# Kernel tuning notes

Measured on AMD Instinct MI355X. Metric: run time of the kernel, lower is better.

## Reference

```python
import jax
import jax.numpy as jnp
from jax import lax
import numpy as np

D_MODEL = 1024
BATCH = 4
SEQ = 4096
DEPTH = 4

GRID_W = 64
CTX_LEN = 256
M_HEADS = 4
M_HEAD_DIM = 256
M_WIDTH = M_HEADS * M_HEAD_DIM
M_CHUNK = 64
M_CONV = 3
A_HEADS = 8
A_NOPE = 128
A_ROPE = 64
A_VDIM = 128
A_QRANK = 384
A_KVRANK = 256
A_QBLOCK = 128
AXIS_ROT = A_ROPE // 2
ROPE_THETA = 10000.0
D_FF = 2816
N_BRANCH = 2
N_MOD = 9
EPS = 1e-6

IN_GROUPS = (('m_q', M_WIDTH), ('m_k', M_WIDTH), ('m_v', M_WIDTH), ('m_o', M_WIDTH), ('m_gate', 4 * M_HEADS), ('a_cq', A_QRANK), ('a_ckv', A_KVRANK), ('a_kr', A_ROPE), ('br_gate', N_BRANCH * D_MODEL))
IN_WIDTH = 4 * M_WIDTH + 4 * M_HEADS + A_QRANK + A_KVRANK + A_ROPE + N_BRANCH * D_MODEL
ALL_GROUPS = ('m_q', 'm_k', 'm_v', 'm_o', 'm_gate', 'a_cq', 'a_ckv', 'a_kr', 'br_gate')
CTX_KV_GROUPS = ('m_k', 'm_v', 'm_gate', 'a_ckv', 'a_kr')


def _rmsnorm(x, g):
    xf = x.astype(jnp.float32)
    y = xf * lax.rsqrt(jnp.mean(xf * xf, axis=-1, keepdims=True) + EPS)
    return (y * g.astype(jnp.float32)).astype(x.dtype)


def _modulate(h, shift, scale):
    return h * (1 + scale) + shift


def _swiglu(h, w_up, w_dn):
    a, b = jnp.split(h @ w_up, 2, axis=-1)
    return (jax.nn.silu(a) * b) @ w_dn


def _short_conv(x, w):
    pad = M_CONV // 2
    T = x.shape[1]
    xp = jnp.pad(x, ((0, 0), (pad, pad), (0, 0)))
    return sum(xp[:, i:i + T] * w[i] for i in range(M_CONV))


def _project(h, w_in, names):
    sizes = dict(IN_GROUPS)
    offs, o = {}, 0
    for name, n in IN_GROUPS:
        offs[name] = o
        o += n
    w = w_in if names == ALL_GROUPS else jnp.concatenate([w_in[:, offs[k]:offs[k] + sizes[k]] for k in names], axis=1)
    z = h @ w
    cuts = np.cumsum([sizes[k] for k in names])[:-1].tolist()
    return dict(zip(names, jnp.split(z, cuts, axis=-1)))


def _rope_tables(row, col):
    inv = ROPE_THETA ** (-jnp.arange(0, AXIS_ROT, 2, dtype=jnp.float32) / AXIS_ROT)
    ang = jnp.concatenate([row[:, None] * inv, col[:, None] * inv], axis=-1)
    return jnp.cos(ang), jnp.sin(ang)


def _rope(x, cos, sin):
    xr = x.astype(jnp.float32).reshape(*x.shape[:-1], A_ROPE // 2, 2)
    x1, x2 = xr[..., 0], xr[..., 1]
    c, s = cos[:, None, :], sin[:, None, :]
    out = jnp.stack([x1 * c - x2 * s, x1 * s + x2 * c], axis=-1)
    return out.reshape(x.shape).astype(x.dtype)


def _mlstm_kvg(z, p):
    B, T = z['m_k'].shape[:2]
    k = jax.nn.silu(_short_conv(z['m_k'], p['w_conv'][:, M_WIDTH:])).reshape(B, T, M_HEADS, M_HEAD_DIM)
    v = z['m_v'].reshape(B, T, M_HEADS, M_HEAD_DIM)
    g = (z['m_gate'] + p['b_gate']).reshape(B, T, 2, 2, M_HEADS)
    return k, v, g


def _mlstm_q(z, p):
    B, T = z['m_q'].shape[:2]
    q = jax.nn.silu(_short_conv(z['m_q'], p['w_conv'][:, :M_WIDTH])) * (M_HEAD_DIM ** -0.5)
    return q.reshape(B, T, M_HEADS, M_HEAD_DIM)


def _mlstm_scan(k, v, ig, fg, state, q=None):
    B, T, H, dh = k.shape
    nc = T // M_CHUNK

    def chunks(a):
        a = a.astype(jnp.float32).reshape(B, nc, M_CHUNK, H, *a.shape[3:])
        return jnp.moveaxis(a, (1, 3), (0, 2))

    xs = (chunks(k), chunks(v), chunks(ig), chunks(jax.nn.log_sigmoid(fg.astype(jnp.float32))))
    if q is not None:
        xs = xs + (chunks(q),)
    tri = jnp.tril(jnp.ones((M_CHUNK, M_CHUNK), dtype=bool))

    def body(carry, xc):
        C, n, m = carry
        kc, vc, ic, lc = xc[:4]
        b = jnp.cumsum(lc, axis=-1)
        bL = b[..., -1]
        end_log = bL[..., None] - b + ic
        m_new = jnp.maximum(bL + m, jnp.max(end_log, axis=-1))
        a_state = jnp.exp(bL + m - m_new)
        w_end = jnp.exp(end_log - m_new[..., None])
        C_new = a_state[..., None, None] * C + jnp.einsum('bhs,bhsk,bhsv->bhkv', w_end, kc, vc)
        n_new = a_state[..., None] * n + jnp.einsum('bhs,bhsk->bhk', w_end, kc)
        new = (C_new, n_new, m_new)
        if q is None:
            return new, None
        qc = xc[4]
        dlog = jnp.where(tri, b[..., :, None] - b[..., None, :] + ic[..., None, :], -jnp.inf)
        inter = b + m[..., None]
        mj = jnp.maximum(inter, jnp.max(dlog, axis=-1))
        s = jnp.einsum('bhjd,bhsd->bhjs', qc, kc) * jnp.exp(dlog - mj[..., None])
        e_inter = jnp.exp(inter - mj)
        num = s @ vc + e_inter[..., None] * (qc @ C)
        den = jnp.sum(s, axis=-1) + e_inter * jnp.einsum('bhjk,bhk->bhj', qc, n)
        h = num / jnp.maximum(jnp.abs(den), jnp.exp(-mj))[..., None]
        return new, h

    state, hs = lax.scan(body, state, xs)
    if q is None:
        return state, None
    return state, jnp.moveaxis(hs, (0, 2), (1, 3)).reshape(B, T, H, dh)


def _identity(a):
    return a


def _flip(a):
    return a[:, ::-1]


def _mlstm_out(h, z, p):
    B, T = h.shape[:2]
    hn = _rmsnorm(h, p['g_mh'].reshape(M_HEADS, M_HEAD_DIM)).astype(z['m_o'].dtype).reshape(B, T, M_WIDTH)
    return jax.nn.sigmoid(z['m_o']) * hn


def _mla_kv(z, p, cos, sin):
    B, T = z['a_ckv'].shape[:2]
    kv = (_rmsnorm(z['a_ckv'], p['g_kva']) @ p['w_ukv']).reshape(B, T, A_HEADS, A_NOPE + A_VDIM)
    k_nope, v = kv[..., :A_NOPE], kv[..., A_NOPE:]
    k_rope = z['a_kr'][:, :, None, :]
    if cos is not None:
        k_rope = _rope(k_rope, cos, sin)
    k = jnp.concatenate([k_nope, jnp.broadcast_to(k_rope, (B, T, A_HEADS, A_ROPE))], axis=-1)
    return k, v


def _mla_q(z, p, cos, sin):
    B, T = z['a_cq'].shape[:2]
    q = (_rmsnorm(z['a_cq'], p['g_qa']) @ p['w_uq']).reshape(B, T, A_HEADS, A_NOPE + A_ROPE)
    q_nope, q_rope = q[..., :A_NOPE], q[..., A_NOPE:]
    if cos is not None:
        q_rope = _rope(q_rope, cos, sin)
    return jnp.concatenate([q_nope, q_rope], axis=-1)


def _attend(q, k, v):
    B, T, H, dqk = q.shape
    blk = min(A_QBLOCK, T)
    nb = T // blk
    scale = dqk ** -0.5
    qb = jnp.moveaxis(q.reshape(B, nb, blk, H, dqk), 1, 0)

    def one(qi):
        s = jnp.einsum('bqhd,bkhd->bhqk', qi, k).astype(jnp.float32) * scale
        pr = jax.nn.softmax(s, axis=-1).astype(v.dtype)
        return jnp.einsum('bhqk,bkhd->bqhd', pr, v)

    o = lax.map(one, qb)
    return jnp.moveaxis(o, 0, 1).reshape(B, T, H * v.shape[-1])


def _merge(hm, ha, z, p):
    g_m, g_a = jnp.split(jax.nn.sigmoid(z['br_gate']), N_BRANCH, axis=-1)
    return (g_m * (hm @ p['w_bm']) + g_a * (ha @ p['w_ba'])) @ p['w_out']


def _token_mix(hc, hx, p, cos, sin, ctx_out):
    zc = _project(hc, p['w_in'], ALL_GROUPS if ctx_out else CTX_KV_GROUPS)
    zx = _project(hx, p['w_in'], ALL_GROUPS)
    B = hx.shape[0]
    kc, vc, gc = _mlstm_kvg(zc, p)
    kx, vx, gx = _mlstm_kvg(zx, p)
    qc = _mlstm_q(zc, p) if ctx_out else None
    qx = _mlstm_q(zx, p)
    state0 = (jnp.zeros((B, M_HEADS, M_HEAD_DIM, M_HEAD_DIM), jnp.float32), jnp.zeros((B, M_HEADS, M_HEAD_DIM), jnp.float32), jnp.zeros((B, M_HEADS), jnp.float32))
    h_ctx, h_lat = 0.0, 0.0
    for d in range(2):
        f = _identity if d == 0 else _flip
        st_c, hcd = _mlstm_scan(f(kc), f(vc), f(gc[:, :, d, 0]), f(gc[:, :, d, 1]), state0, None if qc is None else f(qc))
        _, hxd = _mlstm_scan(f(kx), f(vx), f(gx[:, :, d, 0]), f(gx[:, :, d, 1]), st_c, f(qx))
        h_lat = h_lat + f(hxd)
        if ctx_out:
            h_ctx = h_ctx + f(hcd)
    k_c, v_c = _mla_kv(zc, p, None, None)
    k_x, v_x = _mla_kv(zx, p, cos, sin)
    a_lat = _attend(_mla_q(zx, p, cos, sin), jnp.concatenate([k_c, k_x], axis=1), jnp.concatenate([v_c, v_x], axis=1))
    y_lat = _merge(_mlstm_out(h_lat, zx, p), a_lat, zx, p)
    if not ctx_out:
        return None, y_lat
    a_ctx = _attend(_mla_q(zc, p, None, None), k_c, v_c)
    y_ctx = _merge(_mlstm_out(h_ctx, zc, p), a_ctx, zc, p)
    return y_ctx, y_lat


def setup_inputs(seed: int = 0) -> dict:
    key = jax.random.key(seed)
    ks = jax.random.split(key, 32)
    L, D = DEPTH, D_MODEL

    def nrm(k, shape, s):
        return s * jax.random.normal(k, shape, jnp.float32)

    def gain(k, shape):
        return 1.0 + 0.05 * jax.random.normal(k, shape, jnp.float32)

    ib = nrm(ks[20], (L, 2, M_HEADS), 0.1)
    fb = 3.0 + 3.0 * jax.random.uniform(ks[21], (L, 2, M_HEADS), jnp.float32)
    b_gate = jnp.stack([ib, fb], axis=2).reshape(L, 4 * M_HEADS)
    return {
        'x': nrm(ks[0], (BATCH, SEQ, D), 1.0),
        'c': nrm(ks[1], (BATCH, D), 1.0),
        'ctx': nrm(ks[2], (BATCH, CTX_LEN, D), 1.0),
        'c_ctx': nrm(ks[3], (D,), 1.0),
        'w_ada': nrm(ks[4], (L, D, N_MOD * D), 0.5 * D ** -0.5),
        'b_ada': nrm(ks[5], (L, N_MOD * D), 0.02),
        'g_n1': gain(ks[6], (L, D)),
        'g_n2': gain(ks[7], (L, D)),
        'g_n3': gain(ks[8], (L, D)),
        'w_ff1_up': nrm(ks[9], (L, D, 2 * D_FF), D ** -0.5),
        'w_ff1_dn': nrm(ks[10], (L, D_FF, D), D_FF ** -0.5),
        'w_ff2_up': nrm(ks[11], (L, D, 2 * D_FF), D ** -0.5),
        'w_ff2_dn': nrm(ks[12], (L, D_FF, D), D_FF ** -0.5),
        'w_in': nrm(ks[13], (L, D, IN_WIDTH), D ** -0.5),
        'b_gate': b_gate,
        'w_conv': nrm(ks[14], (L, M_CONV, 2 * M_WIDTH), M_CONV ** -0.5),
        'g_mh': gain(ks[15], (L, M_WIDTH)),
        'g_qa': gain(ks[16], (L, A_QRANK)),
        'g_kva': gain(ks[17], (L, A_KVRANK)),
        'w_uq': nrm(ks[18], (L, A_QRANK, A_HEADS * (A_NOPE + A_ROPE)), A_QRANK ** -0.5),
        'w_ukv': nrm(ks[19], (L, A_KVRANK, A_HEADS * (A_NOPE + A_VDIM)), A_KVRANK ** -0.5),
        'w_bm': nrm(ks[22], (L, M_WIDTH, D), M_WIDTH ** -0.5),
        'w_ba': nrm(ks[23], (L, A_HEADS * A_VDIM, D), (A_HEADS * A_VDIM) ** -0.5),
        'w_out': nrm(ks[24], (L, D, D), D ** -0.5),
        'g_final': gain(ks[25], (D,)),
    }


def reference(x, c, ctx, c_ctx, w_ada, b_ada, g_n1, g_n2, g_n3, w_ff1_up, w_ff1_dn, w_ff2_up, w_ff2_dn, w_in, b_gate, w_conv, g_mh, g_qa, g_kva, w_uq, w_ukv, w_bm, w_ba, w_out, g_final):
    S = x.shape[1]
# ... rest of the reference not shown
```

## Files before the change

### kernel.hip

```cpp
#include <hip/hip_runtime.h>
#include <hip/hip_cooperative_groups.h>
#include <cstdio>
namespace cg = cooperative_groups;

#ifndef DUP_MASK
#define DUP_MASK 0
#endif
#ifndef ONE_LAUNCH
#define ONE_LAUNCH 1
#endif

typedef unsigned short u16;
typedef __attribute__((ext_vector_type(8))) short bf16x8;
typedef __attribute__((ext_vector_type(4))) short s16x4;
typedef __attribute__((ext_vector_type(4))) float f32x4;
typedef __attribute__((ext_vector_type(16))) float f32x16;
typedef __attribute__((ext_vector_type(4))) _Float16 h16x4;
typedef __attribute__((ext_vector_type(4))) unsigned u32x4;
#define DI __device__ __forceinline__
#define MFMA16(a, b, c) __builtin_amdgcn_mfma_f32_16x16x32_bf16((a), (b), (c), 0, 0, 0)
#define MFMA32(a, b, c) __builtin_amdgcn_mfma_f32_32x32x16_bf16((a), (b), (c), 0, 0, 0)

constexpr int D = 1024, NB = 4, SEQ = 4096, NL = 4, CTX = 256;
constexpr int RL = NB * SEQ;
constexpr int RC = NB * CTX;
constexpr int R = RL + RC;
constexpr int DFF = 2816, INW = 6864, ZW = 6912, NMOD = 9;
constexpr float EPS = 1e-6f;
constexpr int NCH = 68;
constexpr int MT = R / 128;

constexpr size_t al(size_t x) { return (x + 255) & ~(size_t)255; }
constexpr size_t OFF_XC = 0;
constexpr size_t OFF_MODS = al(OFF_XC + (size_t)RC * D * 4);
constexpr size_t OFF_ROPE = al(OFF_MODS + (size_t)NL * 5 * NMOD * D * 4);
constexpr size_t OFF_G = al(OFF_ROPE + (size_t)SEQ * 32 * 8);
constexpr size_t OFF_CTR = al(OFF_G + (size_t)32 * NCH * 512 * 4);
constexpr size_t OFF_BAR = al(OFF_CTR + 8 * 16 * 4);
constexpr size_t OFF_WB = al(OFF_BAR + 3456 * 4);
constexpr size_t WB_UP1 = 0;
constexpr size_t WB_DN1 = WB_UP1 + (size_t)2 * DFF * D;
constexpr size_t WB_UP2 = WB_DN1 + (size_t)D * DFF;
constexpr size_t WB_DN2 = WB_UP2 + (size_t)2 * DFF * D;
constexpr size_t WB_IN = WB_DN2 + (size_t)D * DFF;
constexpr size_t WB_UQ = WB_IN + (size_t)ZW * D;
constexpr size_t WB_UKV = WB_UQ + (size_t)1536 * 384;
constexpr size_t WB_BM = WB_UKV + (size_t)2048 * 256;
constexpr size_t WB_BA = WB_BM + (size_t)D * D;
constexpr size_t WB_OUT = WB_BA + (size_t)D * D;
constexpr size_t WB_END = WB_OUT + (size_t)D * D;
constexpr size_t OFF_AN = al(OFF_WB + 2 * WB_END * 2);
constexpr size_t OFF_H = al(OFF_AN + (size_t)R * D * 2);
constexpr size_t OFF_ZQ = al(OFF_H + (size_t)R * DFF * 2);
constexpr size_t OFF_ZK = al(OFF_ZQ + (size_t)R * D * 2);
constexpr size_t OFF_ZV = al(OFF_ZK + (size_t)R * D * 2);
constexpr size_t OFF_ZO = al(OFF_ZV + (size_t)R * D * 2);
constexpr size_t OFF_ZCQ = al(OFF_ZO + (size_t)R * D * 2);
constexpr size_t OFF_ZCKV = al(OFF_ZCQ + (size_t)R * 384 * 2);
constexpr size_t OFF_ZKR = al(OFF_ZCKV + (size_t)R * 256 * 2);
constexpr size_t OFF_ZG = al(OFF_ZKR + (size_t)R * 64 * 2);
constexpr size_t OFF_ZBR = al(OFF_ZG + (size_t)R * 16 * 4);
constexpr size_t OFF_KC = al(OFF_ZBR + (size_t)R * 2048 * 2);
constexpr size_t OFF_KV = al(OFF_KC + (size_t)R * D * 2);
constexpr size_t OFF_CQN = al(OFF_KV + (size_t)R * 2048 * 2);
constexpr size_t OFF_CKVN = al(OFF_CQN + (size_t)R * 384 * 2);
constexpr size_t OFF_KROPE = al(OFF_CKVN + (size_t)R * 256 * 2);
constexpr size_t WS_END = al(OFF_KROPE + (size_t)R * 64 * 2);

constexpr int SMEM_BYTES = 76800;
constexpr int NPH_LAYER = 15;
constexpr int NPH = NL * NPH_LAYER + 1;

struct Params {
  const float *x, *c, *ctx, *c_ctx, *w_ada, *b_ada, *g_n1, *g_n2, *g_n3, *w_ff1_up, *w_ff1_dn, *w_ff2_up, *w_ff2_dn,
      *w_in, *b_gate, *w_conv, *g_mh, *g_qa, *g_kva, *w_uq, *w_ukv, *w_bm, *w_ba, *w_out, *g_final;
  float* out;
  char* ws;
  int ph_lo, ph_hi;
};

DI float bf2f(u16 u) { return __uint_as_float(((unsigned)u) << 16); }
DI u16 f2bf(float x) { return __builtin_bit_cast(u16, (__bf16)x); }
DI unsigned pk2(float a, float b) { return (unsigned)f2bf(a) | ((unsigned)f2bf(b) << 16); }
DI float siluf(float x) { return x / (1.f + __expf(-x)); }
DI float sigmf(float x) { return 1.f / (1.f + __expf(-x)); }
DI float wave_sum(float v) {
#pragma unroll
  for (int o = 32; o > 0; o >>= 1) v += __shfl_xor(v, o);
  return v;
}
DI float wave_max(float v) {
#pragma unroll
  for (int o = 32; o > 0; o >>= 1) v = fmaxf(v, __shfl_xor(v, o));
  return v;
}
DI int tidx() { int t = threadIdx.x; asm volatile("" : "+v"(t)); return t; }
DI unsigned bko(unsigned r, unsigned k, unsigned nkt) { return ((r >> 7) * nkt + (k >> 6)) * 8192u + ((r & 127u) << 6) + (k & 63u); }
DI float* xptr(const Params& p, int r) { return r < RL ? p.out + (size_t)r * D : (float*)(p.ws + OFF_XC) + (size_t)(r - RL) * D; }
DI int modrow(int r) { return r < RL ? (r >> 12) : 4; }
DI bf16x8 tr8(const char* lo, const char* hi) {
  s16x4 a = __builtin_amdgcn_ds_read_tr16_b64_v4i16((s16x4 __attribute__((address_space(3)))*)(lo));
  s16x4 b = __builtin_amdgcn_ds_read_tr16_b64_v4i16((s16x4 __attribute__((address_space(3)))*)(hi));
  return __builtin_shufflevector(a, b, 0, 1, 2, 3, 4, 5, 6, 7);
}


#define XB_TMO      128
#define XB_XCNT(j)  (256  + 64 * (j))
#define XB_XSUB(j)  (1280 + 64 * (j))
#define XB_XGEN(j)  (2304 + 64 * (j))
#define XB_TOP      3328
#define XB_TOPGEN   3392
#define XCD_BAR_WORDS 3456
#define XB_SPIN_CAP (1u << 22)
#define LAS __attribute__((address_space(3)))
DI unsigned xb_ld(unsigned* p) { return __hip_atomic_load(p, __ATOMIC_RELAXED, __HIP_MEMORY_SCOPE_AGENT); }
DI unsigned xb_add(unsigned* p, unsigned v) { return __hip_atomic_fetch_add(p, v, __ATOMIC_RELAXED, __HIP_MEMORY_SCOPE_AGENT); }
DI unsigned xb_xcc_id() { return (unsigned)__builtin_amdgcn_s_getreg((3 << 11) | 20) & 0xFu; }
#define XB_SPIN(cond, bar) do { unsigned _sp = 0; while (cond) { __builtin_amdgcn_s_sleep(1); \
    if ((++_sp & 255u) == 0u) { if (xb_ld(&(bar)[XB_TMO])) break; if (_sp > XB_SPIN_CAP) { atomicAdd(&(bar)[XB_TMO], 1u); break; } } } } while (0)
struct XcdBarrier { unsigned* bar; unsigned x; volatile LAS unsigned* st; };
DI XcdBarrier xcd_barrier_post(unsigned* bar, volatile LAS unsigned* st) {
  XcdBarrier b; b.bar = bar; b.x = xb_xcc_id(); b.st = st;
  if (threadIdx.x == 0) (void)xb_add(&bar[XB_XCNT(b.x)], 1u);
  return b;
}
DI void xcd_barrier_complete(unsigned* bar, unsigned x, unsigned& nloc, unsigned& nx) {
  const unsigned G = gridDim.x * gridDim.y * gridDim.z;
  unsigned sum, cnt, mine, sp = 0u;
  for (;;) {
    sum = 0u; cnt = 0u; mine = 0u;
#pragma unroll
    for (unsigned j = 0; j < 16; ++j) { const unsigned c = xb_ld(&bar[XB_XCNT(j)]); sum += c; cnt += (c > 0u) ? 1u : 0u; mine = (j == x) ? c : mine; }
    if (sum == G) break;
    __builtin_amdgcn_s_sleep(1);
    if ((++sp & 255u) == 0u) { if (xb_ld(&bar[XB_TMO])) break; if (sp > XB_SPIN_CAP) { atomicAdd(&bar[XB_TMO], 1u); break; } }
  }
  nloc = mine > 0u ? mine : 1u; nx = cnt > 0u ? cnt : 1u;
}
DI void xcd_barrier(const XcdBarrier& b) {
  asm volatile("s_waitcnt vmcnt(0)" ::: "memory");
  __syncthreads();
  if (threadIdx.x == 0) {
    unsigned* bar = b.bar;
    __builtin_amdgcn_s_waitcnt(0);
    unsigned nloc = b.st[0], nx = b.st[1];
    if (nloc == 0u) { xcd_barrier_complete(bar, b.x, nloc, nx); b.st[0] = nloc; b.st[1] = nx; }
    const unsigned old = xb_add(&bar[XB_XSUB(b.x)], 1u);
    const unsigned gen = old / nloc;
    if (old + 1u == (gen + 1u) * nloc) {
// ... 281 lines not shown
      for (int n = 0; n < 2; ++n) {
        float o[4];
#pragma unroll
        for (int r = 0; r < 4; ++r) o[r] = siluf(acc[m][n][r]) * acc[m][n + 2][r];
        uint2 v; v.x = pk2(o[0], o[1]); v.y = pk2(o[2], o[3]);
        *(uint2*)(smem + (wr * 64 + 16 * m + fr) * ST16 + (wc * 32 + 16 * n + 4 * fq) * 2) = v;
      }
    __syncthreads();
    const unsigned rbase = mt * 128, cbase = nt * 64;
#pragma unroll
    for (int i = 0; i < 4; ++i) {
      const unsigned id = tid + 256 * i, row = id >> 3, ch = id & 7;
      const uint4 v = *(const uint4*)(smem + row * ST16 + ch * 16);
      *(uint4*)(h + bko(rbase + row, cbase + ch * 8, DFF / 64)) = v;
    }
    __syncthreads();
  }
}

DI void phase_gemm_resid(const Params& p, int mtn, const u16* a, int K, const u16* wt, const float* mods_l, int gate_idx, float coef, char* smem, int bid, int nb) {
  constexpr int NTN = D / 128;
  G_DECL;
  { int tile = vbid(bid, nb); if (tile < mtn * NTN) { int mt, nt; tile_of(tile, NTN, mt, nt); gemm_prefetch(G_ARGS, a, K, wt, K, mt * 128, nt * 128); } }
  for (int tile = vbid(bid, nb); tile < mtn * NTN; tile += nb) {
    int mt, nt; tile_of(tile, NTN, mt, nt);
    f32x4 acc[4][4]; ZERO_ACC(acc);
    gemm_mainloop(G_ARGS, a, K, wt, K, K / 64, mt * 128, nt * 128, acc, smem);
    if (tile + nb < mtn * NTN) { int mt2, nt2; tile_of(tile + nb, NTN, mt2, nt2); gemm_prefetch(G_ARGS, a, K, wt, K, mt2 * 128, nt2 * 128); }
    const int tid = tidx(), lane = tid & 63, wid = tid >> 6, wr = wid >> 1, wc = wid & 1, fr = lane & 15, fq = lane >> 4;
    stage_f32(acc, smem, wr, wc, fr, fq);
    __syncthreads();
    const int r0 = mt * 128;
    const float* md = mods_l + (size_t)modrow(r0) * (NMOD * D) + gate_idx * D + nt * 128;
    float* xb = xptr(p, r0) + nt * 128;
    const unsigned ch = tid & 31;
    const float4 g4 = *(const float4*)(md + ch * 4);
#pragma unroll 4
    for (int i = 0; i < 16; ++i) {
      const unsigned row = (tid >> 5) + 8 * i;
      const float4 v = *(const float4*)(smem + row * ST32 + ch * 16);
      float4* xp = (float4*)(xb + row * (unsigned)D + ch * 4);
      float4 x = *xp;
      x.x += coef * g4.x * v.x; x.y += coef * g4.y * v.y; x.z += coef * g4.z * v.z; x.w += coef * g4.w * v.w;
      *xp = x;
    }
    __syncthreads();
  }
}

DI void phase_inproj(const Params& p, int l, const u16* an, const u16* wt, char* smem, int bid, int nb) {
  constexpr int NTN = ZW / 128;
  char* ws = p.ws;
  G_DECL;
  { int tile = vbid(bid, nb); if (tile < MT * NTN) { int mt, nt; tile_of(tile, NTN, mt, nt); gemm_prefetch(G_ARGS, an, D, wt, D, mt * 128, nt * 128); } }
  for (int tile = vbid(bid, nb); tile < MT * NTN; tile += nb) {
    int mt, nt; tile_of(tile, NTN, mt, nt);
    f32x4 acc[4][4]; ZERO_ACC(acc);
    gemm_mainloop(G_ARGS, an, D, wt, D, D / 64, mt * 128, nt * 128, acc, smem);
    if (tile + nb < MT * NTN) { int mt2, nt2; tile_of(tile + nb, NTN, mt2, nt2); gemm_prefetch(G_ARGS, an, D, wt, D, mt2 * 128, nt2 * 128); }
    const int tid = tidx(), lane = tid & 63, wid = tid >> 6, wr = wid >> 1, wc = wid & 1, fr = lane & 15, fq = lane >> 4;
    if (nt == 37) {
      if (wc == 0) {
        u16* zkr = (u16*)(ws + OFF_ZKR);
#pragma unroll
        for (int m = 0; m < 4; ++m)
#pragma unroll
          for (int n = 0; n < 4; ++n) {
            const unsigned row = mt * 128 + wr * 64 + 16 * m + fr;
            uint2 v; v.x = pk2(acc[m][n][0], acc[m][n][1]); v.y = pk2(acc[m][n][2], acc[m][n][3]);
            *(uint2*)(zkr + row * 64u + 16 * n + 4 * fq) = v;
          }
      } else {
        float* zg = (float*)(ws + OFF_ZG);
        const float4 b4 = *(const float4*)(p.b_gate + l * 16 + 4 * fq);
#pragma unroll
        for (int m = 0; m < 4; ++m) {
          const unsigned row = mt * 128 + wr * 64 + 16 * m + fr;
          float4 v; v.x = acc[m][0][0] + b4.x; v.y = acc[m][0][1] + b4.y; v.z = acc[m][0][2] + b4.z; v.w = acc[m][0][3] + b4.w;
          *(float4*)(zg + row * 16u + 4 * fq) = v;
        }
      }
      continue;
    }
    stage_bf16(acc, smem, wr, wc, fr, fq);
    __syncthreads();
    const int c = nt * 128;
    u16* dst; unsigned ld, c0;
    if (c < 4096) { dst = (u16*)(ws + OFF_ZQ) + (size_t)(c >> 10) * R * D; ld = D; c0 = c & 1023; }
    else if (c < 4480) { dst = (u16*)(ws + OFF_ZCQ); ld = 384; c0 = c - 4096; }
    else if (c < 4736) { dst = (u16*)(ws + OFF_ZCKV); ld = 256; c0 = c - 4480; }
    else { dst = (u16*)(ws + OFF_ZBR); ld = 2048; c0 = c - 4864; }
    const unsigned rbase = mt * 128;
#pragma unroll
    for (int i = 0; i < 8; ++i) {
      const unsigned id = tid + 256 * i, row = id >> 4, ch = id & 15;
      const uint4 v = *(const uint4*)(smem + row * ST16 + ch * 16);
      *(uint4*)(dst + (rbase + row) * ld + c0 + ch * 8) = v;
    }
    __syncthreads();
  }
}

DI void phase_prep(const Params& p, int l, int bid, int nb) {
  const int tid_ = tidx(), lane = tid_ & 63, wid = tid_ >> 6;
  char* ws = p.ws;
  const u16* zq = (const u16*)(ws + OFF_ZQ); const u16* zk = (const u16*)(ws + OFF_ZK);
  u16* qc = (u16*)(ws + OFF_AN); u16* kc = (u16*)(ws + OFF_KC);
  const float* wcv = p.w_conv + (size_t)l * 3 * 2048;
  const float2* tab = (const float2*)(ws + OFF_ROPE);
  for (int r = bid * 4 + wid; r < R; r += nb * 4) {
    int t, T;
    if (r < RL) { t = r & 4095; T = SEQ; } else { t = (r - RL) & 255; T = CTX; }
    const bool hp = t > 0, hn = t < T - 1;
#pragma unroll
    for (int c4 = 0; c4 < 4; ++c4) {
      const int ch = c4 * 512 + lane * 8;
      const bool isq = ch < 1024;
      const u16* src = isq ? zq : zk;
      const int cc = isq ? ch : ch - 1024;
      const uint4 zero = make_uint4(0, 0, 0, 0);
      const uint4 vc = *(const uint4*)(src + (size_t)r * D + cc);
      const uint4 vp = hp ? *(const uint4*)(src + (size_t)(r - 1) * D + cc) : zero;
      const uint4 vn = hn ? *(const uint4*)(src + (size_t)(r + 1) * D + cc) : zero;
      const unsigned pc[4] = {vc.x, vc.y, vc.z, vc.w}, pp[4] = {vp.x, vp.y, vp.z, vp.w}, pn[4] = {vn.x, vn.y, vn.z, vn.w};
      float o[8];
#pragma unroll
      for (int e = 0; e < 8; ++e) {
        const int sh = (e & 1) * 16;
        const float xc = bf2f((u16)(pc[e >> 1] >> sh)), xp = bf2f((u16)(pp[e >> 1] >> sh)), xn = bf2f((u16)(pn[e >> 1] >> sh));
        const float w0 = wcv[ch + e], w1 = wcv[2048 + ch + e], w2 = wcv[4096 + ch + e];
        float y = siluf(xp * w0 + xc * w1 + xn * w2);
        o[e] = isq ? y * 0.0625f : y;
      }
      uint4 ov; ov.x = pk2(o[0], o[1]); ov.y = pk2(o[2], o[3]); ov.z = pk2(o[4], o[5]); ov.w = pk2(o[6], o[7]);
      *(uint4*)((isq ? qc : kc) + (size_t)r * D + cc) = ov;
    }
    {
      const u16* z = (const u16*)(ws + OFF_ZCQ) + (size_t)r * 384;
      float v[6]; float ss = 0.f;
#pragma unroll
      for (int i = 0; i < 6; ++i) { v[i] = bf2f(z[lane + 64 * i]); ss += v[i] * v[i]; }
      ss = wave_sum(ss);
      const float rstd = rsqrtf(ss * (1.f / 384.f) + EPS);
      u16* o = (u16*)(ws + OFF_CQN);
#pragma unroll
      for (int i = 0; i < 6; ++i) o[bko(r, lane + 64 * i, 6)] = f2bf(v[i] * rstd * p.g_qa[l * 384 + lane + 64 * i]);
    }
    {
      const u16* z = (const u16*)(ws + OFF_ZCKV) + (size_t)r * 256;
      float v[4]; float ss = 0.f;
#pragma unroll
      for (int i = 0; i < 4; ++i) { v[i] = bf2f(z[lane + 64 * i]); ss += v[i] * v[i]; }
      ss = wave_sum(ss);
      const float rstd = rsqrtf(ss * (1.f / 256.f) + EPS);
      u16* o = (u16*)(ws + OFF_CKVN);
#pragma unroll
      for (int i = 0; i < 4; ++i) o[bko(r, lane + 64 * i, 4)] = f2bf(v[i] * rstd * p.g_kva[l * 256 + lane + 64 * i]);
    }
    {
      const float v = bf2f(((const u16*)(ws + OFF_ZKR))[(size_t)r * 64 + lane]);
      const float pv = __shfl_xor(v, 1);
      float o = v;
      if (r < RL) {
        const float2 cs = tab[t * 32 + (lane >> 1)];
        o = (lane & 1) ? (pv * cs.y + v * cs.x) : (v * cs.x - pv * cs.y);
      }
      ((u16*)(ws + OFF_KROPE))[(size_t)r * 64 + lane] = f2bf(o);
    }
  }
  {
    const float* zg = (const float*)(ws + OFF_ZG);
    for (int item = bid * 4 + wid; item < 32 * NCH; item += nb * 4) {
      const int stream = item / NCH, n = item - stream * NCH;
      const int b = stream >> 3, hd = (stream >> 1) & 3, dir = stream & 1;
      int base, T, cc;
      if (n < 4) { base = RL + b * CTX; T = CTX; cc = n; } else { base = b * SEQ; T = SEQ; cc = n - 4; }
      const int pos = cc * 64 + lane;
      const int row = base + (dir ? T - 1 - pos : pos);
      const float ig = zg[(size_t)row * 16 + dir * 8 + hd];
      const float fg = zg[(size_t)row * 16 + dir * 8 + 4 + hd];
      const float lf = fminf(fg, 0.f) - log1pf(__expf(-fabsf(fg)));
      float bc = lf;
#pragma unroll
      for (int d = 1; d < 64; d <<= 1) { const float tt = __shfl_up(bc, d); if (lane >= d) bc += tt; }
      const float bL = __shfl(bc, 63);
      const float wv = ig - bc;
      float pm = wv;
#pragma unroll
      for (int d = 1; d < 64; d <<= 1) { const float tt = __shfl_up(pm, d); if (lane >= d) pm = fmaxf(pm, tt); }
      const float endl = bL + wv;
      const float me = wave_max(endl);
      float* g = (float*)(ws + OFF_G) + ((size_t)stream * NCH + n) * 512;
      g[lane] = bc; g[64 + lane] = wv; g[128 + lane] = pm; g[192 + lane] = endl;
      if (lane == 0) { g[256] = bL; g[257] = me; }
    }
  }
}

DI void phase_upproj(const Params& p, const u16* wb, char* smem, int bid, int nb) {
  char* ws = p.ws;
  const float2* tab = (const float2*)(ws + OFF_ROPE);
  u16* qa = (u16*)(ws + OFF_H);
  u16* kv = (u16*)(ws + OFF_KV);
  constexpr int NQ = 12, NKV = 16;
  const int total = MT * (NQ + NKV);
  G_DECL;
#define UP_PREFETCH(T) { const int t_ = (T); if (t_ < MT * NQ) { int m_, n_; tile_of(t_, NQ, m_, n_); gemm_prefetch(G_ARGS, (const u16*)(ws + OFF_CQN), 384, wb + WB_UQ, 384, m_ * 128, n_ * 128); } \
    else if (t_ < total) { int m_, n_; tile_of(t_ - MT * NQ, NKV, m_, n_); gemm_prefetch(G_ARGS, (const u16*)(ws + OFF_CKVN), 256, wb + WB_UKV, 256, m_ * 128, n_ * 128); } }
  for (int tile = vbid(bid, nb); tile < total; tile += nb) {
    const bool isq = tile < MT * NQ;
    int mt, nt;
    f32x4 acc[4][4]; ZERO_ACC(acc);
    UP_PREFETCH(tile)
    if (isq) { tile_of(tile, NQ, mt, nt); gemm_mainloop(G_ARGS, (const u16*)(ws + OFF_CQN), 384, wb + WB_UQ, 384, 6, mt * 128, nt * 128, acc, smem); }
    else { tile_of(tile - MT * NQ, NKV, mt, nt); gemm_mainloop(G_ARGS, (const u16*)(ws + OFF_CKVN), 256, wb + WB_UKV, 256, 4, mt * 128, nt * 128, acc, smem); }
    const int tid = tidx(), lane = tid & 63, wid = tid >> 6, wr = wid >> 1, wc = wid & 1, fr = lane & 15, fq = lane >> 4;
    stage_bf16(acc, smem, wr, wc, fr, fq);
    __syncthreads();
    const unsigned rbase = mt * 128;
    if (isq) {
#pragma unroll
      for (int i = 0; i < 8; ++i) {
        const unsigned id = tid + 256 * i, row = id >> 4, ch = id & 15;
        uint4 v = *(const uint4*)(smem + row * ST16 + ch * 16);
        const unsigned col = nt * 128 + ch * 8, d0 = col % 192u, grow = rbase + row;
        if (d0 >= 128u && grow < (unsigned)RL) {
          const float4* tp = (const float4*)(tab + (grow & 4095u) * 32u + ((d0 - 128u) >> 1));
          const float4 t0 = tp[0], t1 = tp[1];
          float x0, x1;
          x0 = bf2f((u16)(v.x & 0xffff)); x1 = bf2f((u16)(v.x >> 16)); v.x = pk2(x0 * t0.x - x1 * t0.y, x0 * t0.y + x1 * t0.x);
          x0 = bf2f((u16)(v.y & 0xffff)); x1 = bf2f((u16)(v.y >> 16)); v.y = pk2(x0 * t0.z - x1 * t0.w, x0 * t0.w + x1 * t0.z);
          x0 = bf2f((u16)(v.z & 0xffff)); x1 = bf2f((u16)(v.z >> 16)); v.z = pk2(x0 * t1.x - x1 * t1.y, x0 * t1.y + x1 * t1.x);
          x0 = bf2f((u16)(v.w & 0xffff)); x1 = bf2f((u16)(v.w >> 16)); v.w = pk2(x0 * t1.z - x1 * t1.w, x0 * t1.w + x1 * t1.z);
        }
        *(uint4*)(qa + grow * 1536u + col) = v;
      }
    } else {
#pragma unroll
      for (int i = 0; i < 8; ++i) {
        const unsigned id = tid + 256 * i, row = id >> 4, ch = id & 15;
        const uint4 v = *(const uint4*)(smem + row * ST16 + ch * 16);
        *(uint4*)(kv + (rbase + row) * 2048u + nt * 128 + ch * 8) = v;
      }
    }
    __syncthreads();
  }
#undef UP_PREFETCH
}

constexpr int AKS = 400;
constexpr int AVS = 320;
DI void attn_task(const Params& p, int b, int h, int qrow0, int nkt, bool with_latent, char* smem) {
  const int tid = tidx(), lane = tid & 63, wid = tid >> 6, l31 = lane & 31, h2 = lane >> 5;
  char* ws = p.ws;
  const u16* qa = (const u16*)(ws + OFF_H);
  const u16* kvb = (const u16*)(ws + OFF_KV);
  const u16* krp = (const u16*)(ws + OFF_KROPE);
  u16* ao = (u16*)(ws + OFF_H) + (size_t)R * 1536;
  char* Ks = smem; char* Vs = smem + 64 * AKS;
  bf16x8 qf[12];
  {
    const u16* qp = qa + (size_t)(qrow0 + wid * 32 + l31) * 1536 + h * 192 + h2 * 8;
#pragma unroll
    for (int st = 0; st < 12; ++st) qf[st] = *(const bf16x8*)(qp + st * 16);
  }
  uint4 kreg0, kreg1, kreg2, kreg3, kreg4, kreg5, vreg0, vreg1, vreg2, vreg3;
#define KEY_ROW(kt, i) ((kt) < 4 ? (RL + b * CTX + (kt) * 64 + (i)) : (b * SEQ + ((kt) - 4) * 64 + (i)))
#define ATT_KL(kt, i) { const int id = tid + 256 * i, row = id / 24, ch = id - row * 24; const int kr = KEY_ROW(kt, row); \
    const u16* src = ch < 16 ? (kvb + (size_t)kr * 2048 + h * 256 + ch * 8) : (krp + (size_t)kr * 64 + (ch - 16) * 8); kreg##i = *(const uint4*)src; }
#define ATT_VL(kt, i) { const int id = tid + 256 * i, row = id >> 4, ch = id & 15; const int kr = KEY_ROW(kt, row); \
    vreg##i = *(const uint4*)(kvb + (size_t)kr * 2048 + h * 256 + 128 + ch * 8); }
#define ATT_GLOADK(kt) ATT_KL(kt, 0) ATT_KL(kt, 1) ATT_KL(kt, 2) ATT_KL(kt, 3) ATT_KL(kt, 4) ATT_KL(kt, 5)
#define ATT_GLOADV(kt) ATT_VL(kt, 0) ATT_VL(kt, 1) ATT_VL(kt, 2) ATT_VL(kt, 3)
#define ATT_GLOAD(kt) ATT_GLOADK(kt) ATT_GLOADV(kt)
#define ATT_KS(i) { const int id = tid + 256 * i, row = id / 24, ch = id - row * 24; *(uint4*)(Ks + row * AKS + ch * 16) = kreg##i; }
#define ATT_VS(i) { const int id = tid + 256 * i, row = id >> 4, ch = id & 15; *(uint4*)(Vs + row * AVS + ch * 16) = vreg##i; }
#define ATT_SSTORE() ATT_KS(0) ATT_KS(1) ATT_KS(2) ATT_KS(3) ATT_KS(4) ATT_KS(5) ATT_VS(0) ATT_VS(1) ATT_VS(2) ATT_VS(3)
  f32x16 o[4];
#pragma unroll
  for (int n = 0; n < 4; ++n)
#pragma unroll
    for (int i = 0; i < 16; ++i) o[n][i] = 0.f;
  float mrun = -1e30f, lrun = 0.f;
  const float sc = 0.07216878364870322f * 1.4426950408889634f;
  const int i16 = lane & 15, tq = i16 >> 2, tp = i16 & 3, blk = (lane >> 4) & 1;
  ATT_GLOAD(0)
  __syncthreads();
  ATT_SSTORE()
  __syncthreads();
  for (int kt = 0; kt < nkt; ++kt) {
    if (kt + 1 < nkt) { ATT_GLOADK(kt + 1) }
    f32x16 s0, s1;
#pragma unroll
    for (int i = 0; i < 16; ++i) { s0[i] = 0.f; s1[i] = 0.f; }
#pragma unroll
    for (int st = 0; st < 12; ++st) {
      const bf16x8 a0 = *(const bf16x8*)(Ks + l31 * AKS + st * 32 + h2 * 16);
      const bf16x8 a1 = *(const bf16x8*)(Ks + (32 + l31) * AKS + st * 32 + h2 * 16);
      s0 = MFMA32(a0, qf[st], s0);
// ... 269 lines not shown
      const float o1 = sigmf(bf2f((u16)(z.x >> 16))) * v[1] * rstd * g4.y;
      const float o2 = sigmf(bf2f((u16)(z.y & 0xffff))) * v[2] * rstd * g4.z;
      const float o3 = sigmf(bf2f((u16)(z.y >> 16))) * v[3] * rstd * g4.w;
      uint2 o; o.x = pk2(o0, o1); o.y = pk2(o2, o3);
      *(uint2*)(hm + bko(r, hd * 256 + lane * 4, D / 64)) = o;
    }
  }
}

DI void phase_merge(const Params& p, const u16* wb, int mtn, char* smem, int bid, int nb) {
  constexpr int NTN = D / 128;
  char* ws = p.ws;
  const u16* hm = (const u16*)(ws + OFF_KC);
  const u16* ao = (const u16*)(ws + OFF_H) + (size_t)R * 1536;
  const u16* zbr = (const u16*)(ws + OFF_ZBR);
  u16* tt = (u16*)(ws + OFF_AN);
  G_DECL;
  for (int tile = vbid(bid, nb); tile < mtn * NTN; tile += nb) {
    int mt, nt; tile_of(tile, NTN, mt, nt);
    f32x4 acc[4][4]; ZERO_ACC(acc);
    gemm_prefetch(G_ARGS, hm, D, wb + WB_BM, D, mt * 128, nt * 128);
    gemm_mainloop(G_ARGS, hm, D, wb + WB_BM, D, D / 64, mt * 128, nt * 128, acc, smem);
    const unsigned rbase = mt * 128;
    {
      const int tid = tidx(), lane = tid & 63, wid = tid >> 6, wr = wid >> 1, wc = wid & 1, fr = lane & 15, fq = lane >> 4;
      stage_bf16(acc, smem, wr, wc, fr, fq);
      __syncthreads();
#pragma unroll
      for (int i = 0; i < 8; ++i) {
        const unsigned id = tid + 256 * i, row = id >> 4, ch = id & 15;
        const uint4 a = *(const uint4*)(smem + row * ST16 + ch * 16);
        const unsigned grow = rbase + row, col = nt * 128 + ch * 8;
        const uint4 gm = *(const uint4*)(zbr + grow * 2048u + col);
        uint4 o;
#define MRG1(F) o.F = pk2(sigmf(bf2f((u16)(gm.F & 0xffff))) * bf2f((u16)(a.F & 0xffff)), sigmf(bf2f((u16)(gm.F >> 16))) * bf2f((u16)(a.F >> 16)));
        MRG1(x) MRG1(y) MRG1(z) MRG1(w)
#undef MRG1
        *(uint4*)(tt + bko(grow, col, D / 64)) = o;
      }
      __syncthreads();
    }
    ZERO_ACC(acc);
    gemm_prefetch(G_ARGS, ao, D, wb + WB_BA, D, mt * 128, nt * 128);
    gemm_mainloop(G_ARGS, ao, D, wb + WB_BA, D, D / 64, mt * 128, nt * 128, acc, smem);
    const int tid = tidx(), lane = tid & 63, wid = tid >> 6, wr = wid >> 1, wc = wid & 1, fr = lane & 15, fq = lane >> 4;
    stage_bf16(acc, smem, wr, wc, fr, fq);
    __syncthreads();
#pragma unroll
    for (int i = 0; i < 8; ++i) {
      const unsigned id = tid + 256 * i, row = id >> 4, ch = id & 15;
      const uint4 b = *(const uint4*)(smem + row * ST16 + ch * 16);
      const unsigned grow = rbase + row, col = nt * 128 + ch * 8;
      const uint4 a = *(const uint4*)(tt + bko(grow, col, D / 64));
      const uint4 ga = *(const uint4*)(zbr + grow * 2048u + 1024u + col);
      uint4 o;
#define MRG(F) { \
      const float o0 = bf2f((u16)(a.F & 0xffff)) + sigmf(bf2f((u16)(ga.F & 0xffff))) * bf2f((u16)(b.F & 0xffff)); \
      const float o1 = bf2f((u16)(a.F >> 16)) + sigmf(bf2f((u16)(ga.F >> 16))) * bf2f((u16)(b.F >> 16)); \
      o.F = pk2(o0, o1); }
      MRG(x) MRG(y) MRG(z) MRG(w)
#undef MRG
      *(uint4*)(tt + bko(grow, col, D / 64)) = o;
    }
    __syncthreads();
  }
}

__global__ void __launch_bounds__(256, 2) fwd_kernel(Params p) {
  extern __shared__ __attribute__((aligned(16))) char smem[];
  __shared__ __attribute__((aligned(16))) unsigned xbw[4];
  const int bid = blockIdx.x, nb = gridDim.x;
  char* ws = p.ws;
  u16* an = (u16*)(ws + OFF_AN);
  u16* hbuf = (u16*)(ws + OFF_H);
  if (threadIdx.x < 4) xbw[threadIdx.x] = 0u;
  __syncthreads();
  XcdBarrier xb = xcd_barrier_post((unsigned*)(ws + OFF_BAR), (volatile LAS unsigned*)xbw);
  for (int ph = p.ph_lo; ph < p.ph_hi; ++ph) {
    if (ph == NPH - 1) {
      phase_final(p, bid, nb);
    } else {
      const int l = ph / NPH_LAYER, k = ph - l * NPH_LAYER;
      if (k == 0 && l > 0) continue;
      const u16* wb = (const u16*)(ws + OFF_WB) + (size_t)(l & 1) * WB_END;
      const float* mods_l = (const float*)(ws + OFF_MODS) + (size_t)l * 5 * NMOD * D;
      const int mtl = (l == NL - 1) ? RL / 128 : MT;
      const int nrep = ((DUP_MASK >> k) & 1) ? 2 : 1;
      for (int rep = 0; rep < nrep; ++rep) {
      if (rep) xcd_barrier(xb);
      switch (k) {
        case 0:
          if (l == 0) phase_init(p, smem, bid, nb);
          phase_convert(p, l, smem, bid, nb);
          break;
        case 1: phase_norm(p, R, p.g_n1 + l * D, mods_l, 0, 1, an, bid, nb); break;
        case 2: phase_ffn_up(p, MT, an, wb + WB_UP1, hbuf, smem, bid, nb); break;
        case 3: phase_gemm_resid(p, MT, hbuf, DFF, wb + WB_DN1, mods_l, 2, 0.5f, smem, bid, nb); break;
        case 4: phase_norm(p, R, p.g_n2 + l * D, mods_l, 3, 4, an, bid, nb); break;
        case 5: phase_inproj(p, l, an, wb + WB_IN, smem, bid, nb); break;
        case 6: phase_prep(p, l, bid, nb); break;
        case 7: phase_upproj(p, wb, smem, bid, nb); break;
        case 8: phase_mix(p, l + 4 * rep, smem, (volatile LAS unsigned*)&xbw[2], bid, nb); break;
        case 9: phase_mout(p, l, bid, nb); break;
        case 10: phase_merge(p, wb, mtl, smem, bid, nb); break;
        case 11: phase_gemm_resid(p, mtl, an, D, wb + WB_OUT, mods_l, 5, 1.0f, smem, bid, nb); break;
        case 12: phase_norm(p, mtl * 128, p.g_n3 + l * D, mods_l, 6, 7, an, bid, nb); break;
        case 13: phase_ffn_up(p, mtl, an, wb + WB_UP2, hbuf, smem, bid, nb); break;
        case 14: phase_gemm_resid(p, mtl, hbuf, DFF, wb + WB_DN2, mods_l, 8, 0.5f, smem, bid, nb); break;
      }
      }
    }
    if (ph + 1 < p.ph_hi) { if (ph == 0) cg::this_grid().sync(); else xcd_barrier(xb); }
  }
}

extern "C" void kernel_launch(void* const* d_in, const int* in_sizes, int n_in, void* d_out, int out_size, void* d_ws, size_t ws_size, hipStream_t stream) {
  static int grid = 0;
  if (grid == 0) {
    if (n_in != 25 || ws_size < WS_END) { fprintf(stderr, "kernel_launch: unexpected n_in %d or ws_size %zu (< %zu)\n", n_in, ws_size, (size_t)WS_END); grid = -1; return; }
    int dev = 0, cus = 0, per_cu = 0;
    hipGetDevice(&dev);
    hipDeviceGetAttribute(&cus, hipDeviceAttributeMultiprocessorCount, dev);
    hipFuncSetAttribute((const void*)fwd_kernel, hipFuncAttributeMaxDynamicSharedMemorySize, SMEM_BYTES);
    hipOccupancyMaxActiveBlocksPerMultiprocessor(&per_cu, (const void*)fwd_kernel, 256, SMEM_BYTES);
    if (per_cu < 1) per_cu = 1;
    if (per_cu > 2) per_cu = 2;
    grid = cus * per_cu;
    fprintf(stderr, "kernel_launch: grid %d (%d CUs x %d), ws need %zu have %zu\n", grid, cus, per_cu, (size_t)WS_END, ws_size);
  }
  if (grid < 0) return;
  Params p{};
  const float** f = (const float**)&p;
  for (int i = 0; i < 25; ++i) f[i] = (const float*)d_in[i];
  p.out = (float*)d_out; p.ws = (char*)d_ws;
  hipMemsetAsync((char*)d_ws + OFF_CTR, 0, (OFF_WB - OFF_CTR), stream);
#if ONE_LAUNCH
  p.ph_lo = 0; p.ph_hi = NPH;
  void* args[] = {&p};
  hipError_t e = hipLaunchCooperativeKernel((const void*)fwd_kernel, dim3(grid), dim3(256), args, SMEM_BYTES, stream);
  if (e != hipSuccess) fprintf(stderr, "cooperative launch failed: %s (grid %d)\n", hipGetErrorString(e), grid);
#else
  for (int ph = 0; ph < NPH; ++ph) {
    p.ph_lo = ph; p.ph_hi = ph + 1;
    hipLaunchKernelGGL(fwd_kernel, dim3(grid), dim3(256), SMEM_BYTES, stream, p);
  }
#endif
}
```

Baseline: 10.44 ms.

## Fuse MLA latent RMSNorm into in-projection epilogue and up-projection, drop a grid phase

The in-projection GEMM epilogue now writes per-row partial sums of squares for the cq/ckv latent columns into a small workspace. It applies the gain vector and stores the un-normalized latents directly in the blocked layout the up-projection consumes. The up-projection then reduces the partial sums and scales its accumulators by the inverse RMS, since row scaling commutes with the matmul. This removes the separate normalization pass in the prep phase and merges prep and up-projection into one phase, saving a grid-wide barrier. In exchange, it adds extra rounding, because the latents are stored as bf16 before normalization.

New measurement: 10.34 ms. No clear change (-1.0%).

```diff
diff --git a/kernel.hip b/kernel.hip
--- a/kernel.hip
+++ b/kernel.hip
@@ -65,7 +65,8 @@
 constexpr size_t OFF_CQN = al(OFF_KV + (size_t)R * 2048 * 2);
 constexpr size_t OFF_CKVN = al(OFF_CQN + (size_t)R * 384 * 2);
 constexpr size_t OFF_KROPE = al(OFF_CKVN + (size_t)R * 256 * 2);
-constexpr size_t WS_END = al(OFF_KROPE + (size_t)R * 64 * 2);
+constexpr size_t OFF_SS2 = al(OFF_KROPE + (size_t)R * 64 * 2);
+constexpr size_t WS_END = al(OFF_SS2 + (size_t)R * 16 * 4);
 
 constexpr int SMEM_BYTES = 76800;
 constexpr int NPH_LAYER = 15;
@@ -513,20 +514,40 @@
       }
       continue;
     }
+    if (nt >= 32 && nt < 37) {
+      const bool isq = nt < 35;
+      const float* gv = isq ? p.g_qa + l * 384 + (nt - 32) * 128 : p.g_kva + l * 256 + (nt - 35) * 128;
+      float* ss2 = (float*)(ws + OFF_SS2);
+      const int slot = isq ? (nt - 32) * 2 + wc : 8 + (nt - 35) * 2 + wc;
+#pragma unroll
+      for (int m = 0; m < 4; ++m) {
+        float ssum = 0.f;
+#pragma unroll
+        for (int n = 0; n < 4; ++n) ssum += (acc[m][n][0] * acc[m][n][0] + acc[m][n][1] * acc[m][n][1]) + (acc[m][n][2] * acc[m][n][2] + acc[m][n][3] * acc[m][n][3]);
+        ssum += __shfl_xor(ssum, 16); ssum += __shfl_xor(ssum, 32);
+        if (fq == 0) ss2[(unsigned)(mt * 128 + wr * 64 + 16 * m + fr) * 16u + slot] = ssum;
+      }
+#pragma unroll
+      for (int n = 0; n < 4; ++n) {
+        const float4 g4 = *(const float4*)(gv + wc * 64 + 16 * n + 4 * fq);
+#pragma unroll
+        for (int m = 0; m < 4; ++m) { acc[m][n][0] *= g4.x; acc[m][n][1] *= g4.y; acc[m][n][2] *= g4.z; acc[m][n][3] *= g4.w; }
+      }
+    }
     stage_bf16(acc, smem, wr, wc, fr, fq);
     __syncthreads();
     const int c = nt * 128;
-    u16* dst; unsigned ld, c0;
+    u16* dst; unsigned ld, c0; unsigned nkb = 0;
     if (c < 4096) { dst = (u16*)(ws + OFF_ZQ) + (size_t)(c >> 10) * R * D; ld = D; c0 = c & 1023; }
-    else if (c < 4480) { dst = (u16*)(ws + OFF_ZCQ); ld = 384; c0 = c - 4096; }
-    else if (c < 4736) { dst = (u16*)(ws + OFF_ZCKV); ld = 256; c0 = c - 4480; }
+    else if (c < 4480) { dst = (u16*)(ws + OFF_CQN); ld = 384; c0 = c - 4096; nkb = 6; }
+    else if (c < 4736) { dst = (u16*)(ws + OFF_CKVN); ld = 256; c0 = c - 4480; nkb = 4; }
     else { dst = (u16*)(ws + OFF_ZBR); ld = 2048; c0 = c - 4864; }
     const unsigned rbase = mt * 128;
 #pragma unroll
     for (int i = 0; i < 8; ++i) {
       const unsigned id = tid + 256 * i, row = id >> 4, ch = id & 15;
       const uint4 v = *(const uint4*)(smem + row * ST16 + ch * 16);
-      *(uint4*)(dst + (rbase + row) * ld + c0 + ch * 8) = v;
+      *(uint4*)(dst + (nkb ? bko(rbase + row, c0 + ch * 8, nkb) : (rbase + row) * ld + c0 + ch * 8)) = v;
     }
     __syncthreads();
   }
@@ -565,28 +586,6 @@
       }
       uint4 ov; ov.x = pk2(o[0], o[1]); ov.y = pk2(o[2], o[3]); ov.z = pk2(o[4], o[5]); ov.w = pk2(o[6], o[7]);
       *(uint4*)((isq ? qc : kc) + (size_t)r * D + cc) = ov;
-    }
-    {
-      const u16* z = (const u16*)(ws + OFF_ZCQ) + (size_t)r * 384;
-      float v[6]; float ss = 0.f;
-#pragma unroll
-      for (int i = 0; i < 6; ++i) { v[i] = bf2f(z[lane + 64 * i]); ss += v[i] * v[i]; }
-      ss = wave_sum(ss);
-      const float rstd = rsqrtf(ss * (1.f / 384.f) + EPS);
-      u16* o = (u16*)(ws + OFF_CQN);
-#pragma unroll
-      for (int i = 0; i < 6; ++i) o[bko(r, lane + 64 * i, 6)] = f2bf(v[i] * rstd * p.g_qa[l * 384 + lane + 64 * i]);
-    }
-    {
-      const u16* z = (const u16*)(ws + OFF_ZCKV) + (size_t)r * 256;
-      float v[4]; float ss = 0.f;
-#pragma unroll
-      for (int i = 0; i < 4; ++i) { v[i] = bf2f(z[lane + 64 * i]); ss += v[i] * v[i]; }
-      ss = wave_sum(ss);
-      const float rstd = rsqrtf(ss * (1.f / 256.f) + EPS);
-      u16* o = (u16*)(ws + OFF_CKVN);
-#pragma unroll
-      for (int i = 0; i < 4; ++i) o[bko(r, lane + 64 * i, 4)] = f2bf(v[i] * rstd * p.g_kva[l * 256 + lane + 64 * i]);
     }
     {
       const float v = bf2f(((const u16*)(ws + OFF_ZKR))[(size_t)r * 64 + lane]);
@@ -646,6 +645,18 @@
     if (isq) { tile_of(tile, NQ, mt, nt); gemm_mainloop(G_ARGS, (const u16*)(ws + OFF_CQN), 384, wb + WB_UQ, 384, 6, mt * 128, nt * 128, acc, smem); }
     else { tile_of(tile - MT * NQ, NKV, mt, nt); gemm_mainloop(G_ARGS, (const u16*)(ws + OFF_CKVN), 256, wb + WB_UKV, 256, 4, mt * 128, nt * 128, acc, smem); }
     const int tid = tidx(), lane = tid & 63, wid = tid >> 6, wr = wid >> 1, wc = wid & 1, fr = lane & 15, fq = lane >> 4;
+    {
+      const float* ss2 = (const float*)(ws + OFF_SS2);
+#pragma unroll
+      for (int m = 0; m < 4; ++m) {
+        const float* sp = ss2 + (unsigned)(mt * 128 + wr * 64 + 16 * m + fr) * 16u;
+        float rstd;
+        if (isq) { const float4 a = *(const float4*)sp; const float2 b = *(const float2*)(sp + 4); rstd = rsqrtf((((a.x + a.y) + (a.z + a.w)) + (b.x + b.y)) * (1.f / 384.f) + EPS); }
+        else { const float4 a = *(const float4*)(sp + 8); rstd = rsqrtf(((a.x + a.y) + (a.z + a.w)) * (1.f / 256.f) + EPS); }
+#pragma unroll
+        for (int n = 0; n < 4; ++n) { acc[m][n][0] *= rstd; acc[m][n][1] *= rstd; acc[m][n][2] *= rstd; acc[m][n][3] *= rstd; }
+      }
+    }
     stage_bf16(acc, smem, wr, wc, fr, fq);
     __syncthreads();
     const unsigned rbase = mt * 128;
@@ -1081,6 +1092,7 @@
     } else {
       const int l = ph / NPH_LAYER, k = ph - l * NPH_LAYER;
       if (k == 0 && l > 0) continue;
+      if (k == 7) continue;
       const u16* wb = (const u16*)(ws + OFF_WB) + (size_t)(l & 1) * WB_END;
       const float* mods_l = (const float*)(ws + OFF_MODS) + (size_t)l * 5 * NMOD * D;
       const int mtl = (l == NL - 1) ? RL / 128 : MT;
@@ -1097,7 +1109,7 @@
         case 3: phase_gemm_resid(p, MT, hbuf, DFF, wb + WB_DN1, mods_l, 2, 0.5f, smem, bid, nb); break;
         case 4: phase_norm(p, R, p.g_n2 + l * D, mods_l, 3, 4, an, bid, nb); break;
         case 5: phase_inproj(p, l, an, wb + WB_IN, smem, bid, nb); break;
-        case 6: phase_prep(p, l, bid, nb); break;
+        case 6: phase_prep(p, l, bid, nb); phase_upproj(p, wb, smem, bid, nb); break;
         case 7: phase_upproj(p, wb, smem, bid, nb); break;
         case 8: phase_mix(p, l + 4 * rep, smem, (volatile LAS unsigned*)&xbw[2], bid, nb); break;
         case 9: phase_mout(p, l, bid, nb); break;
```
